# Performance work log

Measured on AMD Instinct MI355X. Metric: run time of the kernel, lower is better.

## Reference

```python
"""Hybrid parallel-branch decoder layer (Griffin-style gated merge) with two causal token mixers.

Branch A: chunked gMLP spatial gating (causal lower-triangular 128x128 mixing per channel group).
Branch B: RetNet multi-scale retention in chunkwise-recurrent form (rotary q/k, per-head decay).
Each branch is widened Mamba-style with a SiLU gate path, projected to D_MODEL, merged by
per-channel sigmoid gates, then passed through one output projection, followed by a DeepNorm
post-LayerNorm residual update.

Inputs : x (BATCH, SEQ, D_MODEL) float32 plus per-layer parameters stacked over DEPTH.
Output : (BATCH, SEQ, D_MODEL) float32.
"""
import jax, jax.numpy as jnp
from jax import lax
import numpy as np

D_MODEL = 2048
BATCH = 4
SEQ = 4096
DEPTH = 1

CHUNK = 128
A_WIDTH = D_MODEL
A_GROUPS = 8
A_GROUP_DIM = A_WIDTH // A_GROUPS
R_HEADS = 8
R_QK_DIM = D_MODEL // (2 * R_HEADS)
R_V_DIM = D_MODEL // R_HEADS
R_QK_WIDTH = R_HEADS * R_QK_DIM
R_V_WIDTH = R_HEADS * R_V_DIM
ROPE_BASE = 10000.0
LN_EPS = 1e-5
DEEPNORM_ALPHA = (2 * DEPTH) ** 0.25
DEEPNORM_BETA = (8 * DEPTH) ** -0.25

IN_WIDTHS = (A_WIDTH, A_WIDTH, A_WIDTH,
             R_QK_WIDTH, R_QK_WIDTH, R_V_WIDTH, R_V_WIDTH,
             D_MODEL, D_MODEL)
IN_WIDTH = sum(IN_WIDTHS)
IN_SPLITS = tuple(int(s) for s in np.cumsum(IN_WIDTHS)[:-1])


def standardize(x):
    xf = x.astype(jnp.float32)
    mu = jnp.mean(xf, axis=-1, keepdims=True)
    var = jnp.mean(jnp.square(xf - mu), axis=-1, keepdims=True)
    return ((xf - mu) * lax.rsqrt(var + LN_EPS)).astype(x.dtype)


def layer_norm(x, g, b):
    return standardize(x) * g + b


def rotary(x, positions):
    d = x.shape[-1]
    freqs = ROPE_BASE ** (-jnp.arange(0, d, 2, dtype=jnp.float32) / d)
    ang = positions.astype(jnp.float32)[:, None] * freqs[None, :]
    cos = jnp.cos(ang).astype(x.dtype)[None, :, None, :]
    sin = jnp.sin(ang).astype(x.dtype)[None, :, None, :]
    x1, x2 = x[..., : d // 2], x[..., d // 2:]
    return jnp.concatenate([x1 * cos - x2 * sin, x1 * sin + x2 * cos], axis=-1)


def spatial_gating(u, v, ln_g, ln_b, w_s, b_s):
    bsz, s, _ = v.shape
    n = s // CHUNK
    v = layer_norm(v, ln_g, ln_b).reshape(bsz, n, CHUNK, A_GROUPS, A_GROUP_DIM)
    causal = jnp.tril(jnp.ones((CHUNK, CHUNK), dtype=w_s.dtype))
    ws = w_s * causal[None]
    sv = jnp.einsum('gts,bnsgc->bntgc', ws, v) + b_s.T[None, None, :, :, None]
    return u * sv.reshape(bsz, s, A_WIDTH)


def retention(q, k, v):
    bsz, s, h, dk = q.shape
    dv = v.shape[-1]
    n = s // CHUNK
    dt = q.dtype
    log_gamma = jnp.log1p(-jnp.exp2(-5.0 - jnp.arange(h, dtype=jnp.float32)))
    idx = jnp.arange(CHUNK, dtype=jnp.float32)
    q = q.reshape(bsz, n, CHUNK, h, dk)
    k = (k * (dk ** -0.5)).reshape(bsz, n, CHUNK, h, dk)
    v = v.reshape(bsz, n, CHUNK, h, dv)
    rel = idx[:, None] - idx[None, :]
    decay = jnp.where(rel[None] >= 0,
                      jnp.exp(log_gamma[:, None, None] * jnp.maximum(rel, 0.0)[None]), 0.0).astype(dt)
    scores = jnp.einsum('bnthd,bnshd->bnhts', q, k) * decay[None, None]
    inner = jnp.einsum('bnhts,bnshe->bnthe', scores, v)
    w_state = jnp.exp(log_gamma[None, :] * (CHUNK - 1 - idx)[:, None]).astype(dt)
    kv = jnp.einsum('bnshd,bnshe->bnhde', k * w_state[None, None, :, :, None], v)
    chunk_decay = jnp.exp(log_gamma * CHUNK).astype(kv.dtype)[None, :, None, None]

    def step(state, kv_i):
        return state * chunk_decay + kv_i, state

    init = jnp.zeros((bsz, h, dk, dv), dtype=kv.dtype)
    _, r_prev = lax.scan(step, init, jnp.moveaxis(kv, 1, 0))
    r_prev = jnp.moveaxis(r_prev, 0, 1)
    cross_decay = jnp.exp(log_gamma[None, :] * (idx + 1.0)[:, None]).astype(dt)
    cross = jnp.einsum('bnthd,bnhde->bnthe', q, r_prev) * cross_decay[None, None, :, :, None]
    out = standardize(inner + cross)
    return out.reshape(bsz, s, h * dv)


def setup_inputs(seed: int = 0) -> dict:
    key = jax.random.key(seed)
    ks = jax.random.split(key, 13)
    f32 = jnp.float32
    nrm = lambda k, shape: jax.random.normal(k, shape, dtype=f32)
    x = nrm(ks[0], (BATCH, SEQ, D_MODEL))
    w_in = nrm(ks[1], (DEPTH, D_MODEL, IN_WIDTH)) * D_MODEL ** -0.5
    b_gate = 0.01 * nrm(ks[2], (DEPTH, 2 * D_MODEL))
    ln_v_g = 1.0 + 0.02 * nrm(ks[3], (DEPTH, A_WIDTH))
    ln_v_b = 0.02 * nrm(ks[4], (DEPTH, A_WIDTH))
    w_s = nrm(ks[5], (DEPTH, A_GROUPS, CHUNK, CHUNK)) * CHUNK ** -0.5
    b_s = 1.0 + 0.02 * nrm(ks[6], (DEPTH, A_GROUPS, CHUNK))
    w_oa = nrm(ks[7], (DEPTH, A_WIDTH, D_MODEL)) * (A_WIDTH ** -0.5) * DEEPNORM_BETA
    w_ob = nrm(ks[8], (DEPTH, R_V_WIDTH, D_MODEL)) * (R_V_WIDTH ** -0.5) * DEEPNORM_BETA
    w_out = nrm(ks[9], (DEPTH, D_MODEL, D_MODEL)) * (D_MODEL ** -0.5) * DEEPNORM_BETA
    ln_g = 1.0 + 0.02 * nrm(ks[10], (DEPTH, D_MODEL))
    ln_b = 0.02 * nrm(ks[11], (DEPTH, D_MODEL))
    return {"x": x, "w_in": w_in, "b_gate": b_gate, "ln_v_g": ln_v_g, "ln_v_b": ln_v_b,
            "w_s": w_s, "b_s": b_s, "w_oa": w_oa, "w_ob": w_ob, "w_out": w_out,
            "ln_g": ln_g, "ln_b": ln_b}


def reference(x, w_in, b_gate, ln_v_g, ln_v_b, w_s, b_s, w_oa, w_ob, w_out, ln_g, ln_b):
    bsz, s, _ = x.shape
    positions = jnp.arange(s, dtype=jnp.int32)
    for l in range(DEPTH):
        h = x @ w_in[l]
        a_u, a_v, a_z, r_q, r_k, r_v, r_z, g_a, g_b = jnp.split(h, IN_SPLITS, axis=-1)
        ya = spatial_gating(jax.nn.gelu(a_u), jax.nn.gelu(a_v), ln_v_g[l], ln_v_b[l], w_s[l], b_s[l])
        ya = (ya * jax.nn.silu(a_z)) @ w_oa[l]
        q = rotary(r_q.reshape(bsz, s, R_HEADS, R_QK_DIM), positions)
        k = rotary(r_k.reshape(bsz, s, R_HEADS, R_QK_DIM), positions)
        ret = retention(q, k, r_v.reshape(bsz, s, R_HEADS, R_V_DIM))
        yb = (ret * jax.nn.silu(r_z)) @ w_ob[l]
        ga = jax.nn.sigmoid(g_a + b_gate[l, :D_MODEL])
        gb = jax.nn.sigmoid(g_b + b_gate[l, D_MODEL:])
        out = (ga * ya + gb * yb) @ w_out[l]
        x = layer_norm(DEEPNORM_ALPHA * x + out, ln_g[l], ln_b[l])
    return x
```

## Files before the change

### kernel.hip

```cpp
#include <hip/hip_runtime.h>
#include <hip/hip_cooperative_groups.h>
#include <cstdio>
#include <cstdint>
#include <cmath>
namespace cg = cooperative_groups;

#ifndef MK_N_LAUNCHES
#define MK_N_LAUNCHES 1
#endif

#ifndef MIX_GATE
#define MIX_GATE 1
#endif
#ifndef MIX_KV
#define MIX_KV 1
#endif
#ifndef MIX_RET
#define MIX_RET 1
#endif
#define LAS __attribute__((address_space(3)))
#define GAS __attribute__((address_space(1)))
typedef unsigned short bf16_t;
typedef short bf16x8 __attribute__((ext_vector_type(8)));
typedef float f32x4 __attribute__((ext_vector_type(4)));
typedef float f32x2 __attribute__((ext_vector_type(2)));
typedef unsigned u32x4 __attribute__((ext_vector_type(4)));
typedef unsigned u32x2 __attribute__((ext_vector_type(2)));

constexpr int M = 16384, D = 2048, NIN = 16384, SEQ = 4096, NCH = 32  , CH = 128;
constexpr int NHEAD = 8, DK = 128, DV = 256;
constexpr float LN_EPS = 1e-5f;
constexpr float DN_ALPHA = 1.189207115002721f;
constexpr float K_SCALE = 0.08838834764831845f;

constexpr size_t MiB = 1u << 20;
constexpr size_t WS_CTL = 0;
constexpr size_t WS_WOA = 1 * MiB, WS_WOB = 9 * MiB, WS_WOUT = 17 * MiB;
constexpr size_t WS_CS = 25 * MiB;
constexpr size_t WS_WSM = 27 * MiB;
constexpr size_t WS_C2 = 27 * MiB + 512 * 1024;
constexpr size_t WS_VSTAT = 28 * MiB;
constexpr size_t WS_XB = 32 * MiB, WS_WIN = 96 * MiB;
constexpr size_t WS_UZ = 160 * MiB, WS_VT = 224 * MiB, WS_Q = 288 * MiB, WS_K = 320 * MiB, WS_RVT = 352 * MiB, WS_RZ = 416 * MiB;
constexpr size_t WS_KVT = 32 * MiB, WS_RT = 96 * MiB;
constexpr size_t WS_MB = 224 * MiB;
constexpr size_t WS_SCR = 480 * MiB;
constexpr size_t WS_KT = 480 * MiB;
constexpr size_t WS_END = 512 * MiB;

constexpr int LDS_BYTES = 147456;

__device__ __forceinline__ unsigned f2bf(float f) { unsigned u = __builtin_bit_cast(unsigned, f); return (u + 0x7fffu + ((u >> 16) & 1u)) >> 16; }
__device__ __forceinline__ unsigned pk2(float lo, float hi) { return f2bf(lo) | (f2bf(hi) << 16); }
__device__ __forceinline__ float bf2f(unsigned short b) { return __builtin_bit_cast(float, ((unsigned)b) << 16); }
__device__ __forceinline__ float bflo(unsigned w) { return __builtin_bit_cast(float, w << 16); }
__device__ __forceinline__ float bfhi(unsigned w) { return __builtin_bit_cast(float, w & 0xffff0000u); }
__device__ __forceinline__ float fast_sigmoid(float x) { return __builtin_amdgcn_rcpf(1.0f + __builtin_amdgcn_exp2f(-1.4426950408889634f * x)); }
__device__ __forceinline__ float silu_f(float x) { return x * fast_sigmoid(x); }
__device__ __forceinline__ float gelu_tanh_f(float x) {
    const float t = x * (1.0f + 0.044715f * x * x);
    return x * __builtin_amdgcn_rcpf(1.0f + __builtin_amdgcn_exp2f(-2.302208198f * t));
}
__device__ __forceinline__ float wave_sum(float v) {
#pragma unroll
    for (int o = 1; o < 64; o <<= 1) v += __shfl_xor(v, o);
    return v;
}
#define LDS_WAIT() asm volatile("s_waitcnt lgkmcnt(0)" ::: "memory")
#define VM_WAIT() asm volatile("s_waitcnt vmcnt(0)" ::: "memory")

namespace pg8 {
constexpr int BM = 256, BK = 64, HALF = 128, HTB = HALF * BK * 2  , STAGE_BYTES = 8 * HTB, NXCD = 8, WGM = 8;
constexpr int KDIM = 2048;

__host__ __device__ __forceinline__ int lds_byte(int r, int c) { const int st = (r >> 4) * 2 + (c >> 5), rr = r & 15, cc = c & 31, ob = rr * 64 + cc * 2; return st * 1024 + (ob ^ (((ob >> 9) & 1) << 5)); }
__host__ __device__ __forceinline__ void stage_rc(int b, int& R, int& C) { const int st = b / 1024, sb = b % 1024, swz = sb ^ (((sb >> 9) & 1) << 5); R = (st >> 1) * 16 + swz / 64; C = (st & 1) * 32 + (swz % 64) / 2; }
__host__ __device__ __forceinline__ int perm32(int rho) { const int n = rho >> 4, i = rho & 15; return 8 * (i >> 2) + 4 * n + (i & 3); }

struct Unit { int pm, pn, kind; const char* a; const char* b; };

__device__ __forceinline__ void tile_of(int L, int nM, int nN, int& pm, int& pn) {
    const int nwg = nM * nN; int wgid = L;
    { const int q = nwg / NXCD, r = nwg % NXCD, xcd = wgid % NXCD, off = wgid / NXCD; wgid = (xcd < r ? xcd * (q + 1) : r * (q + 1) + (xcd - r) * q) + off; }
    const int nig = WGM * nN, gid = wgid / nig, fm = gid * WGM, gsz = (nM - fm) < WGM ? (nM - fm) : WGM;
    pm = fm + ((wgid % nig) % gsz); pn = (wgid % nig) / gsz;
}

template <class Epi, class Sched>
__device__ __forceinline__ void gemm_phase(LAS unsigned char* lds, const Sched& S, const Epi& E) {
    const int tid = threadIdx.x, wid = __builtin_amdgcn_readfirstlane(tid >> 6), lane = tid & 63, wr = wid >> 2, wc = wid & 3, fr = lane & 15, fq = lane >> 4;
    constexpr int K = KDIM, nt = K / BK;
    unsigned voffA[2], voffB[2];
#pragma unroll
    for (int i = 0; i < 2; ++i) { int R, C; stage_rc(tid * 16 + i * 8192, R, C); const int Rb = Epi::PERM ? ((R & ~31) + perm32(R & 31)) : R;
        voffA[i] = (unsigned)(R * K + C) * 2u; voffB[i] = (unsigned)(Rb * K + C) * 2u; }
    constexpr size_t kstep = (size_t)(BK * 2);
    constexpr size_t hstep = (size_t)HALF * K * 2;
    const unsigned ldsw = (unsigned)wid * 1024u;
    const int aoff = lds_byte(wr * 64 + fr, fq * 8), boff = lds_byte(wc * 32 + fr, fq * 8);
#define PG8_SA(b, h) (((b) * 2 + (h)) * HTB)
#define PG8_SB(b, h) ((4 + (b) * 2 + (h)) * HTB)
#define PG8_STAGE(bufoff, gbase, voff) do { _Pragma("unroll") for (int _i = 0; _i < 2; ++_i) \
        __builtin_amdgcn_global_load_lds((const unsigned*)((const char*)(gbase) + (voff)[_i]), (LAS unsigned*)(lds + (bufoff) + ldsw + _i * 8192), 16, 0, 0); } while (0)
#define PG8_LDA(dst, b, h) do { _Pragma("unroll") for (int m = 0; m < 4; ++m) _Pragma("unroll") for (int k = 0; k < 2; ++k) dst[m][k] = *(const LAS bf16x8*)(lds + PG8_SA(b, h) + aoff + m * 2048 + k * 1024); } while (0)
#define PG8_LDB(dst, b, h) do { _Pragma("unroll") for (int n = 0; n < 2; ++n) _Pragma("unroll") for (int k = 0; k < 2; ++k) dst[n][k] = *(const LAS bf16x8*)(lds + PG8_SB(b, h) + boff + n * 2048 + k * 1024); } while (0)
#define PG8_MMA(ai, bj, At, Bt) do { __builtin_amdgcn_s_setprio(1); _Pragma("unroll") for (int m = 0; m < 4; ++m) _Pragma("unroll") for (int n = 0; n < 2; ++n) _Pragma("unroll") for (int k = 0; k < 2; ++k) \
        acc[ai][bj][m][n] = __builtin_amdgcn_mfma_f32_16x16x32_bf16(Bt[n][k], At[m][k], acc[ai][bj][m][n], 0, 0, 0); __builtin_amdgcn_s_setprio(0); } while (0)
#define PG8_WAIT_V(n) asm volatile("s_waitcnt vmcnt(" #n ")" ::: "memory")
#define PG8_WAIT_L(n) asm volatile("s_waitcnt lgkmcnt(" #n ")" ::: "memory")
#define PG8_BAR __builtin_amdgcn_s_barrier()
#define PG8_SCHED __builtin_amdgcn_sched_barrier(0)
    Unit cur, nxt; int ui = 0;
    if (!S.next(0, cur)) return;
    f32x4 acc[2][2][4][2];
#pragma unroll
    for (int a = 0; a < 2; ++a)
#pragma unroll
        for (int b = 0; b < 2; ++b)
#pragma unroll
            for (int m = 0; m < 4; ++m)
#pragma unroll
                for (int n = 0; n < 2; ++n) acc[a][b][m][n] = (f32x4){0.f, 0.f, 0.f, 0.f};
    bf16x8 At[4][2], B0[2][2], B1[2][2];
    const char* cA = cur.a; const char* cB = cur.b;
    PG8_STAGE(PG8_SB(0, 0), cB, voffB); PG8_STAGE(PG8_SA(0, 0), cA, voffA); PG8_STAGE(PG8_SB(0, 1), cB + hstep, voffB); PG8_STAGE(PG8_SA(0, 1), cA + hstep, voffA);
    if (wr == 1) PG8_BAR;
    PG8_WAIT_V(4); PG8_BAR;
    PG8_STAGE(PG8_SB(1, 0), cB + kstep, voffB); PG8_STAGE(PG8_SA(1, 0), cA + kstep, voffA); PG8_STAGE(PG8_SB(1, 1), cB + hstep + kstep, voffB);
    PG8_WAIT_V(6); PG8_BAR;
    for (;;) {
        const bool has_next = S.next(ui + 1, nxt);
        const char* nA = has_next ? nxt.a : cA; const char* nB = has_next ? nxt.b : cB;
        for (int t = 0; t < nt; t += 2) {
            const bool last = (t == nt - 2);
            const char* a1 = cA + (size_t)(t + 1) * kstep;
            const char* a2 = last ? nA : cA + (size_t)(t + 2) * kstep; const char* b2 = last ? nB : cB + (size_t)(t + 2) * kstep;
            const char* a3 = a2 + kstep; const char* b3 = b2 + kstep;
            PG8_LDB(B0, 0, 0); PG8_SCHED; PG8_LDA(At, 0, 0); PG8_STAGE(PG8_SA(1, 1), a1 + hstep, voffA);
            PG8_WAIT_L(8); PG8_BAR; PG8_WAIT_L(0); PG8_MMA(0, 0, At, B0); PG8_BAR; PG8_SCHED;
            PG8_LDB(B1, 0, 1); PG8_STAGE(PG8_SB(0, 0), b2, voffB);
            PG8_BAR; PG8_WAIT_L(0); PG8_MMA(0, 1, At, B1); PG8_BAR;
            PG8_LDA(At, 0, 1); PG8_STAGE(PG8_SA(0, 0), a2, voffA);
            PG8_BAR; PG8_WAIT_L(0); PG8_MMA(1, 0, At, B0); PG8_BAR; PG8_SCHED;
            PG8_STAGE(PG8_SB(0, 1), b2 + hstep, voffB);
            PG8_WAIT_V(6); PG8_BAR; PG8_MMA(1, 1, At, B1); PG8_BAR;
            PG8_LDB(B0, 1, 0); PG8_SCHED; PG8_LDA(At, 1, 0); PG8_STAGE(PG8_SA(0, 1), a2 + hstep, voffA);
            PG8_WAIT_L(8); PG8_BAR; PG8_WAIT_L(0); PG8_MMA(0, 0, At, B0); PG8_BAR; PG8_SCHED;
            PG8_LDB(B1, 1, 1); PG8_STAGE(PG8_SB(1, 0), b3, voffB);
            PG8_BAR; PG8_WAIT_L(0); PG8_MMA(0, 1, At, B1); PG8_BAR;
            PG8_LDA(At, 1, 1); PG8_STAGE(PG8_SA(1, 0), a3, voffA);
            PG8_BAR; PG8_WAIT_L(0); PG8_MMA(1, 0, At, B0); PG8_BAR; PG8_SCHED;
            PG8_STAGE(PG8_SB(1, 1), b3 + hstep, voffB);
            PG8_WAIT_V(6); PG8_BAR; PG8_MMA(1, 1, At, B1); PG8_BAR;
        }
        E(acc, cur, wr, wc, fr, fq);
        if (!has_next) break;
#pragma unroll
        for (int a = 0; a < 2; ++a)
#pragma unroll
            for (int b = 0; b < 2; ++b)
#pragma unroll
                for (int m = 0; m < 4; ++m)
#pragma unroll
                    for (int n = 0; n < 2; ++n) acc[a][b][m][n] = (f32x4){0.f, 0.f, 0.f, 0.f};
        cur = nxt; cA = nA; cB = nB; ++ui;
    }
    PG8_WAIT_V(0);
    if (wr == 0) PG8_BAR;
    PG8_BAR;
#undef PG8_SA
#undef PG8_SB
#undef PG8_STAGE
#undef PG8_LDA
#undef PG8_LDB
#undef PG8_MMA
#undef PG8_WAIT_V
#undef PG8_WAIT_L
#undef PG8_BAR
#undef PG8_SCHED
}
}

struct Args {
    const float* in[12];
    float* out; unsigned char* ws;
    float freq[64];
    float lg2[8];
    int ph_lo, ph_hi;
};

enum { KIND_UZ = 0, KIND_V = 1, KIND_Q = 2, KIND_K = 3, KIND_RV = 4, KIND_RZ = 5, KIND_GA = 6, KIND_GB = 7 };
__host__ __device__ __forceinline__ int p1_kind(int pn) { return pn < 16 ? KIND_UZ : pn < 24 ? KIND_V : pn < 28 ? KIND_Q : pn < 32 ? KIND_K : pn < 40 ? KIND_RV : pn < 48 ? KIND_RZ : pn < 56 ? KIND_GA : KIND_GB; }
__host__ __device__ __forceinline__ int p1_col(int rho) {
    const int tile = rho >> 8, w = rho & 255;
    if (tile < 16) return (w < 128) ? 128 * tile + w : 4096 + 128 * tile + (w - 128);
    if (tile < 24) return 2048 + 256 * (tile - 16) + w;
    if (tile < 32) { const int base = tile < 28 ? 6144 : 7168, hp = (tile - 24) & 3, hh = (w & 127) >> 6, d = (w & 63) + 64 * (w >> 7); return base + (2 * hp + hh) * 128 + d; }
    return 8192 + 256 * (tile - 32) + w;
}

struct OrderP1 {
    int G, c; const char* xb; const char* win;
    __device__ __forceinline__ bool next(int i, pg8::Unit& u) const {
        const int L = i * G + c; if (L >= 64 * 64) return false;
        pg8::tile_of(L, 64, 64, u.pm, u.pn); u.kind = p1_kind(u.pn);
        const char* xa = xb + (size_t)u.pm * (256 * 2048 * 2); const char* wb = win + (size_t)u.pn * (256 * 2048 * 2);
        const bool sw = (u.kind == KIND_V) || (u.kind == KIND_RV);
        u.a = sw ? wb : xa; u.b = sw ? xa : wb; return true;
    }
};

struct EpiP1 {
    static constexpr bool PERM = true;
    unsigned char* ws; bf16_t* gout; const float* bgate;
    __device__ __forceinline__ void operator()(const f32x4 (&acc)[2][2][4][2], const pg8::Unit& u, int wr, int wc, int fr, int fq) const {
        const int kind = u.kind;
        bf16_t* const uz = (bf16_t*)(ws + WS_UZ); float* const vstat = (float*)(ws + WS_VSTAT); const f32x2* const cs = (const f32x2*)(ws + WS_CS);
        if (kind == KIND_UZ) {
            const int row0 = u.pm * 256 + wr * 64 + fr, col0 = u.pn * 128 + wc * 32 + 8 * fq;
#pragma unroll
            for (int ai = 0; ai < 2; ++ai)
#pragma unroll
                for (int m = 0; m < 4; ++m) {
                    const f32x4 u0 = acc[ai][0][m][0], u1 = acc[ai][0][m][1], z0 = acc[ai][1][m][0], z1 = acc[ai][1][m][1];
                    float r[8];
#pragma unroll
                    for (int j = 0; j < 4; ++j) { r[j] = gelu_tanh_f(u0[j]) * silu_f(z0[j]); r[4 + j] = gelu_tanh_f(u1[j]) * silu_f(z1[j]); }
                    u32x4 w; w.x = pk2(r[0], r[1]); w.y = pk2(r[2], r[3]); w.z = pk2(r[4], r[5]); w.w = pk2(r[6], r[7]);
                    *(u32x4*)(uz + (size_t)(row0 + ai * 128 + m * 16) * D + col0) = w;
                }
        } else if (kind == KIND_V || kind == KIND_RV) {
            const int chb = (kind == KIND_V ? (u.pn - 16) : (u.pn - 32)) * 256 + wr * 64 + fr;
            bf16_t* dst = (bf16_t*)(ws + (kind == KIND_V ? WS_VT : WS_RVT));
            const int b = u.pm >> 4, nc0 = (u.pm & 15) * 2, s0 = wc * 32 + 8 * fq;
            float ssum[2][8], ssq[2][8];
#pragma unroll
            for (int bj = 0; bj < 2; ++bj)
#pragma unroll
                for (int j = 0; j < 8; ++j) { ssum[bj][j] = 0.f; ssq[bj][j] = 0.f; }
#pragma unroll
            for (int ai = 0; ai < 2; ++ai)
#pragma unroll
                for (int m = 0; m < 4; ++m) {
                    const int ch = chb + ai * 128 + m * 16;
#pragma unroll
                    for (int bj = 0; bj < 2; ++bj) {
                        float r[8];
#pragma unroll
                        for (int j = 0; j < 4; ++j) { r[j] = acc[ai][bj][m][0][j]; r[4 + j] = acc[ai][bj][m][1][j]; }
                        if (kind == KIND_V) {
#pragma unroll
                            for (int j = 0; j < 8; ++j) { r[j] = gelu_tanh_f(r[j]); ssum[bj][j] += r[j]; ssq[bj][j] += r[j] * r[j]; }
                        }
                        u32x4 w; w.x = pk2(r[0], r[1]); w.y = pk2(r[2], r[3]); w.z = pk2(r[4], r[5]); w.w = pk2(r[6], r[7]);
                        *(u32x4*)(dst + ((size_t)((b * NCH + nc0 + bj) * 2048 + ch)) * CH + s0) = w;
                    }
                }
            if (kind == KIND_V) {
#pragma unroll
                for (int bj = 0; bj < 2; ++bj)
#pragma unroll
                    for (int j = 0; j < 8; ++j) {
                        float a = ssum[bj][j], q2 = ssq[bj][j];
                        a += __shfl_xor(a, 1); a += __shfl_xor(a, 2); a += __shfl_xor(a, 4); a += __shfl_xor(a, 8);
                        q2 += __shfl_xor(q2, 1); q2 += __shfl_xor(q2, 2); q2 += __shfl_xor(q2, 4); q2 += __shfl_xor(q2, 8);
                        if (fr == 0) { float* p = vstat + (size_t)(u.pm * 256 + bj * 128 + s0 + j) * 2; atomicAdd(p, a); atomicAdd(p + 1, q2); }
                    }
            }
        } else if (kind == KIND_Q || kind == KIND_K) {
            const int row0 = u.pm * 256 + wr * 64 + fr;
            const int hp = (u.pn - 24) & 3, head = 2 * hp + (wc >> 1), d0 = (wc & 1) * 32 + 8 * fq;
            bf16_t* dst = (bf16_t*)(ws + (kind == KIND_Q ? WS_Q : WS_K)); const float sc = (kind == KIND_Q) ? 1.0f : K_SCALE;
#pragma unroll
            for (int ai = 0; ai < 2; ++ai)
#pragma unroll
                for (int m = 0; m < 4; ++m) {
                    const int row = row0 + ai * 128 + m * 16, pos = row & (SEQ - 1);
                    const f32x4* cp = (const f32x4*)(cs + (size_t)pos * 64 + d0);
                    const f32x4 c01 = cp[0], c23 = cp[1], c45 = cp[2], c67 = cp[3];
                    const float cs8[8] = {c01[0], c01[2], c23[0], c23[2], c45[0], c45[2], c67[0], c67[2]};
                    const float sn8[8] = {c01[1], c01[3], c23[1], c23[3], c45[1], c45[3], c67[1], c67[3]};
                    float o1[8], o2[8];
#pragma unroll
                    for (int j = 0; j < 8; ++j) {
                        const float x1 = (j < 4) ? acc[ai][0][m][0][j & 3] : acc[ai][0][m][1][j & 3];
                        const float x2 = (j < 4) ? acc[ai][1][m][0][j & 3] : acc[ai][1][m][1][j & 3];
                        o1[j] = (x1 * cs8[j] - x2 * sn8[j]) * sc; o2[j] = (x1 * sn8[j] + x2 * cs8[j]) * sc;
                    }
                    u32x4 w1, w2; w1.x = pk2(o1[0], o1[1]); w1.y = pk2(o1[2], o1[3]); w1.z = pk2(o1[4], o1[5]); w1.w = pk2(o1[6], o1[7]);
                    w2.x = pk2(o2[0], o2[1]); w2.y = pk2(o2[2], o2[3]); w2.z = pk2(o2[4], o2[5]); w2.w = pk2(o2[6], o2[7]);
                    bf16_t* rp = dst + (size_t)row * 1024 + head * 128 + d0;
                    *(u32x4*)rp = w1; *(u32x4*)(rp + 64) = w2;
                    if (kind == KIND_K) {
                        bf16_t* tp = (bf16_t*)(ws + WS_KT) + ((size_t)(row >> 7) * 1024 + head * 128 + d0) * CH + (row & 127);
                        const unsigned a1[4] = {w1.x, w1.y, w1.z, w1.w}, a2[4] = {w2.x, w2.y, w2.z, w2.w};
#pragma unroll
                        for (int j = 0; j < 4; ++j) {
                            tp[(2 * j) * CH] = (bf16_t)(a1[j] & 0xffffu); tp[(2 * j + 1) * CH] = (bf16_t)(a1[j] >> 16);
                            tp[(64 + 2 * j) * CH] = (bf16_t)(a2[j] & 0xffffu); tp[(64 + 2 * j + 1) * CH] = (bf16_t)(a2[j] >> 16);
                        }
                    }
                }
        } else if (kind == KIND_RZ) {
            bf16_t* dst = (bf16_t*)(ws + WS_RZ);
            const int row0 = u.pm * 256 + wr * 64 + fr, col0 = (u.pn - 40) * 256 + wc * 32 + 8 * fq;
#pragma unroll
            for (int ai = 0; ai < 2; ++ai)
#pragma unroll
                for (int m = 0; m < 4; ++m) {
                    bf16_t* rowp = dst + (size_t)(row0 + ai * 128 + m * 16) * D + col0;
#pragma unroll
                    for (int bj = 0; bj < 2; ++bj) {
                        const f32x4 v0 = acc[ai][bj][m][0], v1 = acc[ai][bj][m][1];
                        float r[8];
#pragma unroll
                        for (int j = 0; j < 4; ++j) { r[j] = silu_f(v0[j]); r[4 + j] = silu_f(v1[j]); }
                        u32x4 w; w.x = pk2(r[0], r[1]); w.y = pk2(r[2], r[3]); w.z = pk2(r[4], r[5]); w.w = pk2(r[6], r[7]);
                        *(u32x4*)(rowp + bj * 128) = w;
                    }
                }
        } else {
            const int isb = (kind == KIND_GB) ? 1 : 0;
            bf16_t* dst = gout + (size_t)isb * ((size_t)M * D);
            const int row0 = u.pm * 256 + wr * 64 + fr, col0 = (u.pn - 48 - 8 * isb) * 256 + wc * 32 + 8 * fq;
            const float* bp = bgate + isb * 2048 + col0;
            f32x4 bv[2][2];
#pragma unroll
            for (int bj = 0; bj < 2; ++bj)
#pragma unroll
                for (int n = 0; n < 2; ++n) bv[bj][n] = *(const f32x4*)(bp + bj * 128 + 4 * n);
#pragma unroll
            for (int ai = 0; ai < 2; ++ai)
#pragma unroll
                for (int m = 0; m < 4; ++m) {
                    bf16_t* rowp = dst + (size_t)(row0 + ai * 128 + m * 16) * D + col0;
#pragma unroll
                    for (int bj = 0; bj < 2; ++bj) {
                        const f32x4 v0 = acc[ai][bj][m][0] + bv[bj][0], v1 = acc[ai][bj][m][1] + bv[bj][1];
                        float r[8];
#pragma unroll
                        for (int j = 0; j < 4; ++j) { r[j] = fast_sigmoid(v0[j]); r[4 + j] = fast_sigmoid(v1[j]); }
                        u32x4 w; w.x = pk2(r[0], r[1]); w.y = pk2(r[2], r[3]); w.z = pk2(r[4], r[5]); w.w = pk2(r[6], r[7]);
                        *(u32x4*)(rowp + bj * 128) = w;
                    }
                }
        }
    }
};

struct OrderP3 {
    int G, c; const char *apre, *bpre, *woa, *wob;
    __device__ __forceinline__ bool next(int i, pg8::Unit& u) const {
        const int L = (i >> 1) * G + c; if (L >= 64 * 8) return false;
        pg8::tile_of(L, 64, 8, u.pm, u.pn); u.kind = i & 1;
        u.a = (u.kind ? bpre : apre) + (size_t)u.pm * (256 * 2048 * 2); u.b = (u.kind ? wob : woa) + (size_t)u.pn * (256 * 2048 * 2); return true;
    }
};
struct EpiP3 {
    static constexpr bool PERM = true;
    const bf16_t *ga, *gb; bf16_t* mb;
    __device__ __forceinline__ void operator()(const f32x4 (&acc)[2][2][4][2], const pg8::Unit& u, int wr, int wc, int fr, int fq) const {
        const int row0 = u.pm * 256 + wr * 64 + fr, col0 = u.pn * 256 + wc * 32 + 8 * fq;
        const bf16_t* g = u.kind ? gb : ga;
#pragma unroll
        for (int ai = 0; ai < 2; ++ai)
#pragma unroll
            for (int m = 0; m < 4; ++m) {
                const size_t off = (size_t)(row0 + ai * 128 + m * 16) * D + col0;
#pragma unroll
                for (int bj = 0; bj < 2; ++bj) {
                    const u32x4 gw = *(const u32x4*)(g + off + bj * 128);
                    const f32x4 v0 = acc[ai][bj][m][0], v1 = acc[ai][bj][m][1];
                    float r[8] = {bflo(gw.x) * v0[0], bfhi(gw.x) * v0[1], bflo(gw.y) * v0[2], bfhi(gw.y) * v0[3],
                                  bflo(gw.z) * v1[0], bfhi(gw.z) * v1[1], bflo(gw.w) * v1[2], bfhi(gw.w) * v1[3]};
                    if (u.kind) {
                        const u32x4 pw = *(const u32x4*)(mb + off + bj * 128);
                        r[0] += bflo(pw.x); r[1] += bfhi(pw.x); r[2] += bflo(pw.y); r[3] += bfhi(pw.y);
                        r[4] += bflo(pw.z); r[5] += bfhi(pw.z); r[6] += bflo(pw.w); r[7] += bfhi(pw.w);
                    }
                    u32x4 w; w.x = pk2(r[0], r[1]); w.y = pk2(r[2], r[3]); w.z = pk2(r[4], r[5]); w.w = pk2(r[6], r[7]);
                    *(u32x4*)(mb + off + bj * 128) = w;
                }
            }
    }
};

struct OrderP4 {
    int G, c; const char *mb, *wout;
    __device__ __forceinline__ bool next(int i, pg8::Unit& u) const {
        const int L = i * G + c; if (L >= 64 * 8) return false;
        pg8::tile_of(L, 64, 8, u.pm, u.pn); u.kind = 0;
        u.a = mb + (size_t)u.pm * (256 * 2048 * 2); u.b = wout + (size_t)u.pn * (256 * 2048 * 2); return true;
    }
};
struct EpiP4 {
    static constexpr bool PERM = false;
    const float* x; float* out;
    __device__ __forceinline__ void operator()(const f32x4 (&acc)[2][2][4][2], const pg8::Unit& u, int wr, int wc, int fr, int fq) const {
        const int row0 = u.pm * 256 + wr * 64 + fr, col0 = u.pn * 256 + wc * 32 + 4 * fq;
#pragma unroll
        for (int ai = 0; ai < 2; ++ai)
#pragma unroll
            for (int m = 0; m < 4; ++m) {
                const size_t off = (size_t)(row0 + ai * 128 + m * 16) * D + col0;
#pragma unroll
                for (int bj = 0; bj < 2; ++bj)
#pragma unroll
                    for (int n = 0; n < 2; ++n) {
                        const f32x4 xv = *(const f32x4*)(x + off + bj * 128 + n * 16);
                        *(f32x4*)(out + off + bj * 128 + n * 16) = xv * DN_ALPHA + acc[ai][bj][m][n];
                    }
            }
    }
};


#ifndef MK_XCD_BARRIER
#define MK_XCD_BARRIER 1
#endif
constexpr int CW_BAR = 4096;
constexpr size_t CTL_ZERO_BYTES = 65536;
#define XB_TMO      128
#define XB_XCNT(j)  (256  + 64 * (j))
#define XB_XSUB(j)  (1280 + 64 * (j))
#define XB_XGEN(j)  (2304 + 64 * (j))
#define XB_TOP      3328
#define XB_TOPGEN   3392
#define XCD_BAR_WORDS 3456
#define XB_SPIN_CAP (1u << 18)
__device__ __forceinline__ unsigned xb_ld(unsigned* p)              { return __hip_atomic_load(p, __ATOMIC_RELAXED, __HIP_MEMORY_SCOPE_AGENT); }
__device__ __forceinline__ unsigned xb_add(unsigned* p, unsigned v) { return __hip_atomic_fetch_add(p, v, __ATOMIC_RELAXED, __HIP_MEMORY_SCOPE_AGENT); }
__device__ __forceinline__ unsigned xb_xcc_id() { return (unsigned)__builtin_amdgcn_s_getreg((3 << 11) | 20) & 0xFu; }
#define XB_SPIN(cond, bar) do { unsigned _sp = 0; while (cond) { __builtin_amdgcn_s_sleep(1); \
    if ((++_sp & 255u) == 0u) { if (xb_ld(&(bar)[XB_TMO])) break; if (_sp > XB_SPIN_CAP) { atomicAdd(&(bar)[XB_TMO], 1u); break; } } } } while (0)
struct XcdBarrier { unsigned* bar; unsigned x; volatile LAS unsigned* st; };
__device__ __forceinline__ XcdBarrier xcd_barrier_post(unsigned* bar, volatile LAS unsigned* st) {
    XcdBarrier b; b.bar = bar; b.x = xb_xcc_id(); b.st = st;
    if (threadIdx.x == 0) (void)xb_add(&bar[XB_XCNT(b.x)], 1u);
    return b;
}
__device__ __forceinline__ void xcd_barrier_complete(unsigned* bar, unsigned x, unsigned& nloc, unsigned& nx) {
    const unsigned G = gridDim.x * gridDim.y * gridDim.z;
    unsigned sum, cnt, mine, sp = 0u;
    for (;;) {
        sum = 0u; cnt = 0u; mine = 0u;
#pragma unroll
        for (unsigned j = 0; j < 16; ++j) { const unsigned c = xb_ld(&bar[XB_XCNT(j)]); sum += c; cnt += (c > 0u) ? 1u : 0u; mine = (j == x) ? c : mine; }
        if (sum == G) break;
        __builtin_amdgcn_s_sleep(1);
        if ((++sp & 255u) == 0u) { if (xb_ld(&bar[XB_TMO])) break; if (sp > XB_SPIN_CAP) { atomicAdd(&bar[XB_TMO], 1u); break; } }
    }
    nloc = mine > 0u ? mine : 1u; nx = cnt > 0u ? cnt : 1u;
}
__device__ __forceinline__ void xcd_barrier(const XcdBarrier& b) {
    asm volatile("s_waitcnt vmcnt(0)" ::: "memory");
    __syncthreads();
    if (threadIdx.x == 0) {
        unsigned* bar = b.bar;
        __builtin_amdgcn_s_waitcnt(0);
        unsigned nloc = b.st[0], nx = b.st[1];
        if (nloc == 0u) { xcd_barrier_complete(bar, b.x, nloc, nx); b.st[0] = nloc; b.st[1] = nx; }
        const unsigned old = xb_add(&bar[XB_XSUB(b.x)], 1u);
        const unsigned gen = old / nloc;
        if (old + 1u == (gen + 1u) * nloc) {
            __builtin_amdgcn_fence(__ATOMIC_RELEASE, "agent");
            asm volatile("s_waitcnt vmcnt(0)" ::: "memory");
            const unsigned og = xb_add(&bar[XB_TOP], 1u);
            const unsigned tg = og / nx;
            if (og + 1u == (tg + 1u) * nx) xb_add(&bar[XB_TOPGEN], 1u);
            else XB_SPIN(xb_ld(&bar[XB_TOPGEN]) == tg, bar);
            __builtin_amdgcn_fence(__ATOMIC_ACQUIRE, "agent");
            xb_add(&bar[XB_XGEN(b.x)], 1u);
            asm volatile("s_waitcnt vmcnt(0)" ::: "memory");
        } else {
            XB_SPIN(xb_ld(&bar[XB_XGEN(b.x)]) == gen, bar);
            __builtin_amdgcn_fence(__ATOMIC_ACQUIRE, "agent");
            asm volatile("s_waitcnt vmcnt(0)" ::: "memory");
        }
    }
    __syncthreads();
}

struct Frame {
    LAS unsigned char* lds;
    int tid, lane, wave, vcu, G;
};

__device__ __forceinline__ void p0_transpose_item(const float* W, int N, bf16_t* WT, int row_dst0, int n_src0, int k0, LAS float* scr, int lane) {
    float tv[32];
#pragma unroll
    for (int i = 0; i < 32; ++i) tv[i] = W[(size_t)(k0 + 2 * i + (lane >> 5)) * N + n_src0 + (lane & 31)];
#pragma unroll
    for (int i = 0; i < 32; ++i) scr[(2 * i + (lane >> 5)) * 33 + (lane & 31)] = tv[i];
    LDS_WAIT(); asm volatile("" ::: "memory");
    const int c = lane & 7;
#pragma unroll
    for (int j = 0; j < 4; ++j) { const int n = (lane >> 3) + 8 * j; const LAS float* s = scr + (8 * c) * 33 + n;
        u32x4 o; o.x = pk2(s[0 * 33], s[1 * 33]); o.y = pk2(s[2 * 33], s[3 * 33]); o.z = pk2(s[4 * 33], s[5 * 33]); o.w = pk2(s[6 * 33], s[7 * 33]);
        *(u32x4*)(WT + (size_t)(row_dst0 + n) * 2048 + k0 + 8 * c) = o; }
    LDS_WAIT(); asm volatile("" ::: "memory");
}
__device__ __forceinline__ void sincos_d(float a, float& c, float& s) {
    const double x = (double)a;
    const double kq = __builtin_rint(x * 0.63661977236758134308);
    double y = __builtin_fma(-kq, 1.57079632679489655800e+00, x);
    y = __builtin_fma(-kq, 6.12323399573676603587e-17, y);
    const double y2 = y * y;
    double sp = -7.6471637318198164759e-13;
    sp = sp * y2 + 1.6059043836821614599e-10; sp = sp * y2 - 2.5052108385441718775e-08; sp = sp * y2 + 2.7557319223985890653e-06;
    sp = sp * y2 - 1.9841269841269841270e-04; sp = sp * y2 + 8.3333333333333333333e-03; sp = sp * y2 - 1.6666666666666666667e-01;
    const double sy = y + y * y2 * sp;
    double cp = 4.7794773323873852974e-14;
    cp = cp * y2 - 1.1470745597729724714e-11; cp = cp * y2 + 2.0876756987868098979e-09; cp = cp * y2 - 2.7557319223985890653e-07;
    cp = cp * y2 + 2.4801587301587301587e-05; cp = cp * y2 - 1.3888888888888888889e-03; cp = cp * y2 + 4.1666666666666666667e-02; cp = cp * y2 - 0.5;
    const double cy = 1.0 + y2 * cp;
    const int qd = ((int)kq) & 3;
    const double cc = (qd == 0) ? cy : (qd == 1) ? -sy : (qd == 2) ? -cy : sy;
    const double ss = (qd == 0) ? sy : (qd == 1) ? cy : (qd == 2) ? -sy : -cy;
    c = (float)cc; s = (float)ss;
}

__device__ __forceinline__ void p0_prologue(const Frame& F, const Args& a) {
    unsigned char* ws = a.ws;
    const int gt = F.vcu * 512 + F.tid, NT = F.G * 512;
    const int gw = F.vcu * 8 + F.wave, NGW = F.G * 8;
    { f32x4* p = (f32x4*)(ws + WS_VSTAT); for (int i = gt; i < M * 2 / 4; i += NT) p[i] = (f32x4){0.f, 0.f, 0.f, 0.f}; }
    { f32x2* cs = (f32x2*)(ws + WS_CS);
      for (int i = gt; i < SEQ * 64; i += NT) { const int pos = i >> 6, j = i & 63; const float ang = (float)pos * a.freq[j]; float c, s; sincos_d(ang, c, s); cs[i] = (f32x2){c, s}; } }
    { const float* w_s = a.in[5]; bf16_t* wsm = (bf16_t*)(ws + WS_WSM); float* c2 = (float*)(ws + WS_C2);
      for (int r = gt; r < 8 * 128; r += NT) { const int t = r & 127; float sum = 0.f;
          for (int s = 0; s < 128; ++s) { const float v = (s <= t) ? w_s[(size_t)r * 128 + s] : 0.f; const unsigned b = f2bf(v); wsm[(size_t)r * 128 + s] = (bf16_t)b; sum += bf2f((bf16_t)b); }
          c2[r] = sum; } }
    { const f32x4* x4 = (const f32x4*)a.in[0]; u32x4* xb = (u32x4*)(ws + WS_XB);
      for (int i = gt; i < M * D / 8; i += 4 * NT) { f32x4 v0[4], v1[4];
#pragma unroll
          for (int j = 0; j < 4; ++j) { v0[j] = x4[2 * (i + j * NT)]; v1[j] = x4[2 * (i + j * NT) + 1]; }
#pragma unroll
          for (int j = 0; j < 4; ++j) { u32x4 o; o.x = pk2(v0[j][0], v0[j][1]); o.y = pk2(v0[j][2], v0[j][3]); o.z = pk2(v1[j][0], v1[j][1]); o.w = pk2(v1[j][2], v1[j][3]); xb[i + j * NT] = o; } } }
    { LAS float* scr = (LAS float*)(F.lds + F.wave * 16384);
      constexpr int I_IN = (2048 / 64) * (NIN / 32), I_S = (2048 / 64) * (2048 / 32);
      for (int it = gw; it < I_IN + 3 * I_S; it += NGW) {
          if (it < I_IN) { const int kb = it & 31, rb = it >> 5; p0_transpose_item(a.in[1], NIN, (bf16_t*)(ws + WS_WIN), rb * 32, p1_col(rb * 32), kb * 64, scr, F.lane); }
          else { const int r = it - I_IN, w = r / I_S, q = r % I_S, kb = q & 31, rb = q >> 5;
              const float* W = (w == 0) ? a.in[7] : (w == 1) ? a.in[8] : a.in[9]; bf16_t* WT = (bf16_t*)(ws + (w == 0 ? WS_WOA : w == 1 ? WS_WOB : WS_WOUT));
              p0_transpose_item(W, 2048, WT, rb * 32, rb * 32, kb * 64, scr, F.lane); }
      } }
}

__device__ __forceinline__ void naive_gate_unit(const Frame& F, const Args& a, int unit) {
    unsigned char* ws = a.ws;
    const int g = unit & 7, n = (unit >> 3) & 31, b = unit >> 8;
    const int t0 = b * SEQ + n * CH, c0 = g * 256;
    LAS float* vn = (LAS float*)F.lds;
    LAS float* mu = (LAS float*)(F.lds + 131072);
    LAS float* rs = mu + 128;
    const float* vstat = (const float*)(ws + WS_VSTAT);
    const bf16_t* vT = (const bf16_t*)(ws + WS_VT) + (size_t)((b * NCH + n) * 2048 + c0) * CH;
    const float* lng = a.in[3]; const float* lnb = a.in[4]; const float* w_s = a.in[5]; const float* b_s = a.in[6];
    bf16_t* uz = (bf16_t*)(ws + WS_UZ);
    __syncthreads();
    if (F.tid < 128) { const float s1 = vstat[(size_t)(t0 + F.tid) * 2], s2 = vstat[(size_t)(t0 + F.tid) * 2 + 1]; const float m = s1 * (1.0f / 2048.0f); float var = s2 * (1.0f / 2048.0f) - m * m; var = var > 0.f ? var : 0.f;
        mu[F.tid] = m; rs[F.tid] = 1.0f / sqrtf(var + LN_EPS); }
    __syncthreads();
    for (int i = F.tid; i < 256 * 128; i += 512) { const int c = i >> 7, s = i & 127; const float v = bf2f(vT[i]);
        vn[s * 256 + c] = (v - mu[s]) * rs[s] * lng[c0 + c] + lnb[c0 + c]; }
    __syncthreads();
    const int c = F.tid & 255, th = F.tid >> 8;
    for (int t = th; t < 128; t += 2) {
        const float* wrow = w_s + ((size_t)g * 128 + t) * 128;
        float acc = 0.f;
        for (int s = 0; s <= t; ++s) acc += wrow[s] * vn[s * 256 + c];
        const float sv = acc + b_s[g * 128 + t];
        bf16_t* p = uz + (size_t)(t0 + t) * D + c0 + c;
        *p = (bf16_t)f2bf(bf2f(*p) * sv);
    }
}
__device__ __forceinline__ void naive_kv_unit(const Frame& F, const Args& a, int unit) {
    unsigned char* ws = a.ws;
    const int n = unit & 31, h = (unit >> 5) & 7, b = unit >> 8;
    const int t0 = b * SEQ + n * CH;
    LAS float* kw = (LAS float*)F.lds;
    LAS bf16_t* vs = (LAS bf16_t*)(F.lds + 65536);
    const bf16_t* kg = (const bf16_t*)(ws + WS_K);
    const bf16_t* rvT = (const bf16_t*)(ws + WS_RVT) + (size_t)((b * NCH + n) * 2048 + h * 256) * CH;
    bf16_t* kvT = (bf16_t*)(ws + WS_KVT) + (size_t)((b * 8 + h) * NCH + n) * (256 * 128);
    const float lg = a.lg2[h];
    __syncthreads();
    for (int i = F.tid; i < 128 * 128; i += 512) { const int s = i >> 7, d = i & 127; kw[i] = bf2f(kg[(size_t)(t0 + s) * 1024 + h * 128 + d]) * __builtin_amdgcn_exp2f(lg * (float)(127 - s)); }
    for (int i = F.tid; i < 256 * 128; i += 512) vs[i] = rvT[i];
    __syncthreads();
    const int d = F.tid & 127, eq = F.tid >> 7;
    for (int j0 = 0; j0 < 64; j0 += 8) {
        float acc[8];
#pragma unroll
        for (int j = 0; j < 8; ++j) acc[j] = 0.f;
        for (int s = 0; s < 128; ++s) { const float kv = kw[s * 128 + d];
#pragma unroll
            for (int j = 0; j < 8; ++j) acc[j] += kv * bf2f(vs[(eq * 64 + j0 + j) * 128 + s]); }
#pragma unroll
        for (int j = 0; j < 8; ++j) kvT[(size_t)(eq * 64 + j0 + j) * 128 + d] = (bf16_t)f2bf(acc[j]);
    }
}
__device__ __forceinline__ void scan_phase(const Frame& F, const Args& a) {
    unsigned char* ws = a.ws;
    const int gt = F.vcu * 512 + F.tid, NT = F.G * 512;
    for (int v = gt; v < 32 * 32768 / 8; v += NT) {
        const int bh = v >> 12, off = (v & 4095) * 8;
        const float cd = __builtin_amdgcn_exp2f(a.lg2[bh & 7] * 128.0f);
        const bf16_t* src = (const bf16_t*)(ws + WS_KVT) + (size_t)bh * NCH * 32768 + off;
        bf16_t* dst = (bf16_t*)(ws + WS_RT) + (size_t)bh * NCH * 32768 + off;
        float R[8];
#pragma unroll
        for (int j = 0; j < 8; ++j) R[j] = 0.f;
        for (int n0 = 0; n0 < NCH; n0 += 8) {
            u32x4 kvv[8];
#pragma unroll
            for (int j = 0; j < 8; ++j) kvv[j] = *(const u32x4*)(src + (size_t)(n0 + j) * 32768);
#pragma unroll
            for (int j = 0; j < 8; ++j) { const u32x4 kv = kvv[j];
                u32x4 o; o.x = pk2(R[0], R[1]); o.y = pk2(R[2], R[3]); o.z = pk2(R[4], R[5]); o.w = pk2(R[6], R[7]);
                *(u32x4*)(dst + (size_t)(n0 + j) * 32768) = o;
                R[0] = R[0] * cd + bflo(kv.x); R[1] = R[1] * cd + bfhi(kv.x); R[2] = R[2] * cd + bflo(kv.y); R[3] = R[3] * cd + bfhi(kv.y);
                R[4] = R[4] * cd + bflo(kv.z); R[5] = R[5] * cd + bfhi(kv.z); R[6] = R[6] * cd + bflo(kv.w); R[7] = R[7] * cd + bfhi(kv.w); }
        }
    }
}
__device__ __forceinline__ void naive_ret_unit(const Frame& F, const Args& a, int unit) {
    unsigned char* ws = a.ws;
    const int n = unit & 31, h = (unit >> 5) & 7, b = unit >> 8;
    const int t0 = b * SEQ + n * CH;
    constexpr int RS = 130;
    LAS bf16_t* qs = (LAS bf16_t*)F.lds;
    LAS bf16_t* ks = qs + 128 * RS;
    LAS bf16_t* ps = ks + 128 * RS;
    LAS bf16_t* rs_ = ps + 128 * RS;
    LAS float* st = (LAS float*)(rs_ + 128 * RS);
    const bf16_t* qg = (const bf16_t*)(ws + WS_Q); const bf16_t* kg = (const bf16_t*)(ws + WS_K);
    const bf16_t* rvT = (const bf16_t*)(ws + WS_RVT) + (size_t)((b * NCH + n) * 2048 + h * 256) * CH;
    const bf16_t* RT = (const bf16_t*)(ws + WS_RT) + (size_t)((b * 8 + h) * NCH + n) * (256 * 128);
    bf16_t* rz = (bf16_t*)(ws + WS_RZ);
    float* oscr = (float*)(ws + WS_SCR) + (size_t)blockIdx.x * (128 * 256);
    const float lg = a.lg2[h];
    __syncthreads();
    for (int i = F.tid; i < 128 * 128; i += 512) { const int r = i >> 7, d = i & 127;
        qs[r * RS + d] = qg[(size_t)(t0 + r) * 1024 + h * 128 + d]; ks[r * RS + d] = kg[(size_t)(t0 + r) * 1024 + h * 128 + d]; }
    if (F.tid < 256) st[F.tid] = 0.f;
    __syncthreads();
    { const int t = F.tid >> 2;
      for (int j = 0; j < 32; ++j) { const int s = (F.tid & 3) + 4 * j; float acc = 0.f;
          if (s <= t) { for (int d = 0; d < 128; ++d) acc += bf2f(qs[t * RS + d]) * bf2f(ks[s * RS + d]); acc *= __builtin_amdgcn_exp2f(lg * (float)(t - s)); }
          ps[t * RS + s] = (bf16_t)f2bf(acc); } }
    __syncthreads();
    const int e = F.tid & 127, th = F.tid >> 7;
    for (int eh = 0; eh < 2; ++eh) {
        for (int i = F.tid; i < 128 * 128; i += 512) { const int r = i >> 7, c = i & 127; ks[r * RS + c] = rvT[(size_t)(eh * 128 + r) * 128 + c]; rs_[r * RS + c] = RT[(size_t)(eh * 128 + r) * 128 + c]; }
        __syncthreads();
        for (int t = th; t < 128; t += 4) {
            float inner = 0.f, cross = 0.f;
            for (int s = 0; s <= t; ++s) inner += bf2f(ps[t * RS + s]) * bf2f(ks[e * RS + s]);
            for (int d = 0; d < 128; ++d) cross += bf2f(qs[t * RS + d]) * bf2f(rs_[e * RS + d]);
            const float o = inner + cross * __builtin_amdgcn_exp2f(lg * (float)(t + 1));
            oscr[t * 256 + eh * 128 + e] = o;
            const float s1 = wave_sum(o), s2 = wave_sum(o * o);
            if (F.lane == 0) { atomicAdd((float*)&st[t * 2], s1); atomicAdd((float*)&st[t * 2 + 1], s2); }
        }
        __syncthreads();
    }
    for (int eh = 0; eh < 2; ++eh)
        for (int t = th; t < 128; t += 4) {
            const float mean = st[t * 2] * (1.0f / 256.0f); float var = st[t * 2 + 1] * (1.0f / 256.0f) - mean * mean; var = var > 0.f ? var : 0.f;
            const float rstd = 1.0f / sqrtf(var + LN_EPS);
            const float o = oscr[t * 256 + eh * 128 + e];
            bf16_t* p = rz + (size_t)(t0 + t) * D + h * 256 + eh * 128 + e;
            *p = (bf16_t)f2bf((o - mean) * rstd * bf2f(*p));
        }
}

#define MFMA16(X, Y, C) __builtin_amdgcn_mfma_f32_16x16x32_bf16((X), (Y), (C), 0, 0, 0)
__device__ __forceinline__ bf16x8 ldfrag(const bf16_t* p) { return *(const bf16x8*)p; }
__device__ __forceinline__ bf16x8 pack8(const float (&v)[8]) { u32x4 w; w.x = pk2(v[0], v[1]); w.y = pk2(v[2], v[3]); w.z = pk2(v[4], v[5]); w.w = pk2(v[6], v[7]); return __builtin_bit_cast(bf16x8, w); }
__device__ __forceinline__ void unpack8(bf16x8 f, float (&v)[8]) { const u32x4 w = __builtin_bit_cast(u32x4, f); v[0] = bflo(w.x); v[1] = bfhi(w.x); v[2] = bflo(w.y); v[3] = bfhi(w.y); v[4] = bflo(w.z); v[5] = bfhi(w.z); v[6] = bflo(w.w); v[7] = bfhi(w.w); }

__device__ __forceinline__ void gate_task(const Args& a, int task, int lane) {
    unsigned char* ws = a.ws;
    const int w = task & 7, unit = task >> 3, g = unit & 7, n = (unit >> 3) & 31, b = unit >> 8;
// ... 281 lines not shown
```

Measured before the change: 1.935 ms.

## Restructure GEMM inner loop, use hardware bf16 pack, fuse gelu-silu, parallelize prologue

The bf16 GEMM main loop is regrouped so both B fragments load together and two MFMA blocks issue per barrier, with the global staging order changed and waits adjusted, which halves the number of barrier/wait points. Float-to-bf16 packing now uses the hardware conversion builtin instead of manual rounding. The gelu*silu epilogue is fused so it needs one reciprocal instead of two. The prologue's masked w_s conversion is spread across wave lanes with a wave reduction instead of running a serial loop per thread. Fewer sync points cut stalls but allow less interleaving of loads and math.

```diff
diff --git a/kernel.hip b/kernel.hip
--- a/kernel.hip
+++ b/kernel.hip
@@ -51,15 +51,19 @@
 constexpr int LDS_BYTES = 147456;
 
 __device__ __forceinline__ unsigned f2bf(float f) { unsigned u = __builtin_bit_cast(unsigned, f); return (u + 0x7fffu + ((u >> 16) & 1u)) >> 16; }
-__device__ __forceinline__ unsigned pk2(float lo, float hi) { return f2bf(lo) | (f2bf(hi) << 16); }
+typedef __bf16 hwbf16x2 __attribute__((ext_vector_type(2)));
+__device__ __forceinline__ unsigned pk2(float lo, float hi) { const f32x2 v = {lo, hi}; const hwbf16x2 b = __builtin_convertvector(v, hwbf16x2); return __builtin_bit_cast(unsigned, b); }
 __device__ __forceinline__ float bf2f(unsigned short b) { return __builtin_bit_cast(float, ((unsigned)b) << 16); }
 __device__ __forceinline__ float bflo(unsigned w) { return __builtin_bit_cast(float, w << 16); }
 __device__ __forceinline__ float bfhi(unsigned w) { return __builtin_bit_cast(float, w & 0xffff0000u); }
 __device__ __forceinline__ float fast_sigmoid(float x) { return __builtin_amdgcn_rcpf(1.0f + __builtin_amdgcn_exp2f(-1.4426950408889634f * x)); }
 __device__ __forceinline__ float silu_f(float x) { return x * fast_sigmoid(x); }
 __device__ __forceinline__ float gelu_tanh_f(float x) {
-    const float t = x * (1.0f + 0.044715f * x * x);
-    return x * __builtin_amdgcn_rcpf(1.0f + __builtin_amdgcn_exp2f(-2.302208198f * t));
+    return x * __builtin_amdgcn_rcpf(1.0f + __builtin_amdgcn_exp2f(x * (-2.302208198f - 0.10294324f * x * x)));
+}
+__device__ __forceinline__ float gelu_silu_f(float u, float z) {
+    const float e1 = __builtin_amdgcn_exp2f(u * (-2.302208198f - 0.10294324f * u * u)), e2 = __builtin_amdgcn_exp2f(-1.4426950408889634f * z);
+    return (u * z) * __builtin_amdgcn_rcpf((1.0f + e1) * (1.0f + e2));
 }
 __device__ __forceinline__ float wave_sum(float v) {
 #pragma unroll
@@ -69,6 +73,9 @@
 #define LDS_WAIT() asm volatile("s_waitcnt lgkmcnt(0)" ::: "memory")
 #define VM_WAIT() asm volatile("s_waitcnt vmcnt(0)" ::: "memory")
 
+#ifndef PG8_SP2
+#define PG8_SP2 1
+#endif
 namespace pg8 {
 constexpr int BM = 256, BK = 64, HALF = 128, HTB = HALF * BK * 2  , STAGE_BYTES = 8 * HTB, NXCD = 8, WGM = 8;
 constexpr int KDIM = 2048;
@@ -123,11 +130,19 @@
                 for (int n = 0; n < 2; ++n) acc[a][b][m][n] = (f32x4){0.f, 0.f, 0.f, 0.f};
     bf16x8 At[4][2], B0[2][2], B1[2][2];
     const char* cA = cur.a; const char* cB = cur.b;
+#if PG8_SP2
+    PG8_STAGE(PG8_SB(0, 0), cB, voffB); PG8_STAGE(PG8_SB(0, 1), cB + hstep, voffB); PG8_STAGE(PG8_SA(0, 0), cA, voffA); PG8_STAGE(PG8_SA(0, 1), cA + hstep, voffA);
+    if (wr == 1) PG8_BAR;
+    PG8_WAIT_V(2); PG8_BAR;
+    PG8_STAGE(PG8_SB(1, 0), cB + kstep, voffB); PG8_STAGE(PG8_SA(1, 0), cA + kstep, voffA); PG8_STAGE(PG8_SB(1, 1), cB + hstep + kstep, voffB);
+    PG8_WAIT_V(6); PG8_BAR;
+#else
     PG8_STAGE(PG8_SB(0, 0), cB, voffB); PG8_STAGE(PG8_SA(0, 0), cA, voffA); PG8_STAGE(PG8_SB(0, 1), cB + hstep, voffB); PG8_STAGE(PG8_SA(0, 1), cA + hstep, voffA);
     if (wr == 1) PG8_BAR;
     PG8_WAIT_V(4); PG8_BAR;
     PG8_STAGE(PG8_SB(1, 0), cB + kstep, voffB); PG8_STAGE(PG8_SA(1, 0), cA + kstep, voffA); PG8_STAGE(PG8_SB(1, 1), cB + hstep + kstep, voffB);
     PG8_WAIT_V(6); PG8_BAR;
+#endif
     for (;;) {
         const bool has_next = S.next(ui + 1, nxt);
         const char* nA = has_next ? nxt.a : cA; const char* nB = has_next ? nxt.b : cB;
@@ -136,6 +151,17 @@
             const char* a1 = cA + (size_t)(t + 1) * kstep;
             const char* a2 = last ? nA : cA + (size_t)(t + 2) * kstep; const char* b2 = last ? nB : cB + (size_t)(t + 2) * kstep;
             const char* a3 = a2 + kstep; const char* b3 = b2 + kstep;
+#if PG8_SP2
+            PG8_LDB(B0, 0, 0); PG8_LDB(B1, 0, 1); PG8_SCHED; PG8_LDA(At, 0, 0); PG8_STAGE(PG8_SA(1, 1), a1 + hstep, voffA);
+            PG8_WAIT_V(8); PG8_WAIT_L(0); PG8_BAR; PG8_MMA(0, 0, At, B0); PG8_MMA(0, 1, At, B1); PG8_BAR; PG8_SCHED;
+            PG8_LDA(At, 0, 1); PG8_STAGE(PG8_SB(0, 0), b2, voffB); PG8_STAGE(PG8_SB(0, 1), b2 + hstep, voffB); PG8_STAGE(PG8_SA(0, 0), a2, voffA);
+            PG8_WAIT_V(8); PG8_WAIT_L(0); PG8_BAR; PG8_MMA(1, 0, At, B0); PG8_MMA(1, 1, At, B1); PG8_BAR; PG8_SCHED;
+            PG8_LDB(B0, 1, 0); PG8_LDB(B1, 1, 1); PG8_SCHED; PG8_LDA(At, 1, 0); PG8_STAGE(PG8_SA(0, 1), a2 + hstep, voffA);
+            PG8_WAIT_V(8); PG8_WAIT_L(0); PG8_BAR; PG8_MMA(0, 0, At, B0); PG8_MMA(0, 1, At, B1); PG8_BAR; PG8_SCHED;
+            PG8_LDA(At, 1, 1); PG8_STAGE(PG8_SB(1, 0), b3, voffB); PG8_STAGE(PG8_SB(1, 1), b3 + hstep, voffB); PG8_STAGE(PG8_SA(1, 0), a3, voffA);
+            PG8_WAIT_V(8); PG8_WAIT_L(0); PG8_BAR; PG8_MMA(1, 0, At, B0); PG8_MMA(1, 1, At, B1); PG8_BAR; PG8_SCHED;
+        }
+#else
             PG8_LDB(B0, 0, 0); PG8_SCHED; PG8_LDA(At, 0, 0); PG8_STAGE(PG8_SA(1, 1), a1 + hstep, voffA);
             PG8_WAIT_L(8); PG8_BAR; PG8_WAIT_L(0); PG8_MMA(0, 0, At, B0); PG8_BAR; PG8_SCHED;
             PG8_LDB(B1, 0, 1); PG8_STAGE(PG8_SB(0, 0), b2, voffB);
@@ -153,6 +179,7 @@
             PG8_STAGE(PG8_SB(1, 1), b3 + hstep, voffB);
             PG8_WAIT_V(6); PG8_BAR; PG8_MMA(1, 1, At, B1); PG8_BAR;
         }
+#endif
         E(acc, cur, wr, wc, fr, fq);
         if (!has_next) break;
 #pragma unroll
@@ -225,7 +252,7 @@
                     const f32x4 u0 = acc[ai][0][m][0], u1 = acc[ai][0][m][1], z0 = acc[ai][1][m][0], z1 = acc[ai][1][m][1];
                     float r[8];
 #pragma unroll
-                    for (int j = 0; j < 4; ++j) { r[j] = gelu_tanh_f(u0[j]) * silu_f(z0[j]); r[4 + j] = gelu_tanh_f(u1[j]) * silu_f(z1[j]); }
+                    for (int j = 0; j < 4; ++j) { r[j] = gelu_silu_f(u0[j], z0[j]); r[4 + j] = gelu_silu_f(u1[j], z1[j]); }
                     u32x4 w; w.x = pk2(r[0], r[1]); w.y = pk2(r[2], r[3]); w.z = pk2(r[4], r[5]); w.w = pk2(r[6], r[7]);
                     *(u32x4*)(uz + (size_t)(row0 + ai * 128 + m * 16) * D + col0) = w;
                 }
@@ -528,9 +555,12 @@
     { f32x2* cs = (f32x2*)(ws + WS_CS);
       for (int i = gt; i < SEQ * 64; i += NT) { const int pos = i >> 6, j = i & 63; const float ang = (float)pos * a.freq[j]; float c, s; sincos_d(ang, c, s); cs[i] = (f32x2){c, s}; } }
     { const float* w_s = a.in[5]; bf16_t* wsm = (bf16_t*)(ws + WS_WSM); float* c2 = (float*)(ws + WS_C2);
-      for (int r = gt; r < 8 * 128; r += NT) { const int t = r & 127; float sum = 0.f;
-          for (int s = 0; s < 128; ++s) { const float v = (s <= t) ? w_s[(size_t)r * 128 + s] : 0.f; const unsigned b = f2bf(v); wsm[(size_t)r * 128 + s] = (bf16_t)b; sum += bf2f((bf16_t)b); }
-          c2[r] = sum; } }
+      for (int r = gw; r < 8 * 128; r += NGW) { const int t = r & 127; const int s0 = 2 * F.lane;
+          const f32x2 v = *(const f32x2*)(w_s + (size_t)r * 128 + s0);
+          const unsigned b0 = f2bf((s0 <= t) ? v[0] : 0.f), b1 = f2bf((s0 + 1 <= t) ? v[1] : 0.f);
+          *(unsigned*)(wsm + (size_t)r * 128 + s0) = b0 | (b1 << 16);
+          const float sum = wave_sum(bf2f((bf16_t)b0) + bf2f((bf16_t)b1));
+          if (F.lane == 0) c2[r] = sum; } }
     { const f32x4* x4 = (const f32x4*)a.in[0]; u32x4* xb = (u32x4*)(ws + WS_XB);
       for (int i = gt; i < M * D / 8; i += 4 * NT) { f32x4 v0[4], v1[4];
 #pragma unroll
```

Result: faster. 1.862 ms (-3.8%).
